# Kernel optimization log

Hardware: AMD Instinct MI355X
Metric: run time of the kernel (lower is better)

## Reference

```python
import jax, jax.numpy as jnp
from jax import lax

D_MODEL = 2048
BATCH = 4
SEQ = 2048
DEPTH = 2
DEC_BATCH = 128
DEC_SEQ = 8

N_MIXERS = 2
N_A_LAYERS = (DEPTH + 1) // 2
N_B_LAYERS = DEPTH // 2
TOK_WIDTH = 3 * D_MODEL // 4
MEM_WIDTH = D_MODEL - TOK_WIDTH
MEM_HEADS = 4
MEM_HEAD_DIM = MEM_WIDTH // MEM_HEADS
N_MEM = 256
A_HEAD_DIM = 64
A_HEADS = TOK_WIDTH // A_HEAD_DIM
A_DECAY_RANK = 96
A_ICLR_RANK = 96
A_GATE_RANK = 256
A_SPLITS = (TOK_WIDTH, 2 * TOK_WIDTH, 3 * TOK_WIDTH, 3 * TOK_WIDTH + A_DECAY_RANK, 3 * TOK_WIDTH + A_DECAY_RANK + A_ICLR_RANK)
A_PROJ = 3 * TOK_WIDTH + A_DECAY_RANK + A_ICLR_RANK + A_GATE_RANK
B_EXPAND = 128
B_HEADS = TOK_WIDTH // B_EXPAND
B_HEAD_V = TOK_WIDTH // B_HEADS
B_PROJ = 4 * TOK_WIDTH
CHUNK = 64
D_FF = 5632
CONV_W = 3
RMS_EPS = 1e-6
GN_EPS = 64e-5


def rmsnorm(x, g):
    xf = x.astype(jnp.float32)
    y = xf * lax.rsqrt(jnp.mean(xf * xf, axis=-1, keepdims=True) + RMS_EPS)
    return (y * g.astype(jnp.float32)).astype(x.dtype)


def memory_attend(q, mem_k, mem_v):
    s = jnp.einsum('bthd,bmhd->bhtm', q, mem_k).astype(jnp.float32) * (MEM_HEAD_DIM ** -0.5)
    p = jax.nn.softmax(s, axis=-1).astype(mem_v.dtype)
    o = jnp.einsum('bhtm,bmhd->bthd', p, mem_v)
    return o.reshape(q.shape[0], q.shape[1], MEM_WIDTH)


def rwkv7_mix(p, p_prev, s0, P, j):
    b, t, _ = p.shape
    f32 = jnp.float32
    xm = p + P['a_mu'][j] * (p_prev - p)
    r, k, v, xw, xa, xg = jnp.split(xm, A_SPLITS, axis=-1)
    w = -jax.nn.softplus(-(P['a_w0'][j] + jnp.tanh(xw) @ P['a_w2'][j])) - 0.5
    decay = jnp.exp(-jnp.exp(w.astype(f32)))
    a = jax.nn.sigmoid(P['a_a0'][j] + xa @ P['a_a2'][j])
    g = jax.nn.sigmoid(xg) @ P['a_g2'][j]
    heads = lambda z: z.astype(f32).reshape(b, t, A_HEADS, A_HEAD_DIM)
    kk = heads(k * P['a_k_k'][j])
    kk = kk * lax.rsqrt(jnp.maximum(jnp.sum(kk * kk, axis=-1, keepdims=True), 1e-24))
    k = k * (1.0 + (a - 1.0) * P['a_k_a'][j])
    r_h, k_h, v_h, a_h, d_h = heads(r), heads(k), heads(v), heads(a), heads(decay)

    def step(S, inp):
        r_t, k_t, v_t, kk_t, b_t, d_t = inp
        S = (S * d_t[:, :, None, :]
             - jnp.einsum('bhvk,bhk->bhv', S, kk_t)[..., None] * b_t[:, :, None, :]
             + v_t[..., None] * k_t[:, :, None, :])
        return S, jnp.einsum('bhvk,bhk->bhv', S, r_t)

    tm = lambda z: jnp.swapaxes(z, 0, 1)
    s_fin, y = lax.scan(step, s0.astype(f32), (tm(r_h), tm(k_h), tm(v_h), tm(kk), tm(kk * a_h), tm(d_h)))
    y = tm(y)
    mu = jnp.mean(y, axis=-1, keepdims=True)
    var = jnp.mean(jnp.square(y - mu), axis=-1, keepdims=True)
    yn = ((y - mu) * lax.rsqrt(var + GN_EPS)).reshape(b, t, TOK_WIDTH)
    yn = yn * P['a_ln_w'][j].astype(f32) + P['a_ln_b'][j].astype(f32)
    r_k = P['a_r_k'][j].astype(f32).reshape(A_HEADS, A_HEAD_DIM)
    bonus = (jnp.sum(r_h * k_h * r_k, axis=-1, keepdims=True) * v_h).reshape(b, t, TOK_WIDTH)
    out = (yn + bonus) * g.astype(f32)
    return out.astype(p.dtype), s_fin


def gla_chunked(q, k, v, log_f, s0):
    b, t, h, _ = q.shape
    vd = v.shape[-1]
    c = CHUNK if t % CHUNK == 0 else t
    n = t // c
    to_chunks = lambda z: z.astype(jnp.float32).reshape(b, n, c, h, z.shape[-1]).transpose(1, 0, 3, 2, 4)
    qc, kc, vc, gc = to_chunks(q), to_chunks(k), to_chunks(v), to_chunks(log_f)
    bc = jnp.cumsum(gc, axis=3)
    mask = jnp.tril(jnp.ones((c, c), dtype=bool))
    mid = (c - 1) // 2

    def step(S, inp):
        q_, k_, v_, b_ = inp
        m = b_[:, :, mid:mid + 1, :]
        att = jnp.einsum('bhtk,bhsk->bhts', q_ * jnp.exp(b_ - m), k_ * jnp.exp(m - b_))
        att = jnp.where(mask, att, 0.0)
        o = jnp.einsum('bhts,bhsv->bhtv', att, v_) + jnp.einsum('bhtk,bhkv->bhtv', q_ * jnp.exp(b_), S)
        b_last = b_[:, :, -1:, :]
        S = jnp.exp(b_last[:, :, 0, :])[..., None] * S + jnp.einsum('bhsk,bhsv->bhkv', k_ * jnp.exp(b_last - b_), v_)
        return S, o

    s_fin, o = lax.scan(step, s0.astype(jnp.float32), (qc, kc, vc, bc))
    o = o.transpose(1, 0, 3, 2, 4).reshape(b, t, h, vd)
    return o, s_fin


def hgrn2_mix(p, s0, lb, g_norm):
    b, t, _ = p.shape
    f32 = jnp.float32
    q, f, i, og = jnp.split(p, 4, axis=-1)
    fg = lb + (1.0 - lb) * jax.nn.sigmoid(f.astype(f32))
    heads = lambda z, d: z.astype(f32).reshape(b, t, B_HEADS, d)
    o, s_fin = gla_chunked(heads(jax.nn.silu(q), B_EXPAND), heads(1.0 - fg, B_EXPAND),
                           heads(i, B_HEAD_V), heads(jnp.log(fg), B_EXPAND), s0)
    o = rmsnorm(o, g_norm).reshape(b, t, TOK_WIDTH)
    out = o * jax.nn.silu(og.astype(f32))
    return out.astype(p.dtype), s_fin


def conv_ffn(h, buf, w_up, conv_w, conv_b, w_down):
    t = h.shape[1]
    a, v = jnp.split(h @ w_up, 2, axis=-1)
    a_ext = jnp.concatenate([buf.astype(a.dtype), a], axis=1)
    c = conv_b
    for tap in range(CONV_W):
        c = c + a_ext[:, tap:tap + t] * conv_w[tap]
    y = (jax.nn.gelu(c) * v) @ w_down
    return y, a_ext[:, t:]


def trunk(x, mem_k, mem_v, st_rwkv, st_shift, st_hgrn, st_conv, P):
    b, t, _ = x.shape
    lb_all = jnp.cumsum(jax.nn.softmax(P['b_lower_bounds'].astype(jnp.float32), axis=0), axis=0)
    lb_all = lb_all - lb_all[0]
    new_rwkv, new_shift, new_hgrn, new_conv = [], [], [], []
    for layer in range(DEPTH):
        j = layer // N_MIXERS
        h = rmsnorm(x, P['norm_mix'][layer])
        if layer % N_MIXERS == 0:
            h_ext = jnp.concatenate([st_shift[j][:, None, :].astype(h.dtype), h], axis=1)
            p_ext = h_ext @ P['a_w_in'][j]
            p = p_ext[:, 1:]
            tok, s_new = rwkv7_mix(p[..., MEM_WIDTH:], p_ext[:, :-1, MEM_WIDTH:], st_rwkv[j], P, j)
            new_rwkv.append(s_new)
            new_shift.append(h[:, -1])
            w_out = P['a_w_out'][j]
        else:
            p = h @ P['b_w_in'][j]
            tok, s_new = hgrn2_mix(p[..., MEM_WIDTH:], st_hgrn[j], lb_all[layer], P['b_g_norm'][j])
            new_hgrn.append(s_new)
            w_out = P['b_w_out'][j]
        q_mem = p[..., :MEM_WIDTH].reshape(b, t, MEM_HEADS, MEM_HEAD_DIM)
        mem_o = memory_attend(q_mem, mem_k[layer], mem_v[layer])
        x = x + jnp.concatenate([tok, mem_o.astype(tok.dtype)], axis=-1) @ w_out
        f, c_new = conv_ffn(rmsnorm(x, P['norm_ffn'][layer]), st_conv[layer], P['ffn_w_up'][layer],
                            P['ffn_conv_w'][layer], P['ffn_conv_b'][layer], P['ffn_w_down'][layer])
        new_conv.append(c_new)
        x = x + f
    return (rmsnorm(x, P['norm_final']), jnp.stack(new_rwkv), jnp.stack(new_shift),
            jnp.stack(new_hgrn), jnp.stack(new_conv))


def setup_inputs(seed: int = 0) -> dict:
    key = jax.random.key(seed)
    ks = iter(jax.random.split(key, 48))
    nrm = lambda shape, scale=1.0: jax.random.normal(next(ks), shape, jnp.float32) * scale
    uni = lambda shape, lo, hi: jax.random.uniform(next(ks), shape, jnp.float32, lo, hi)
    D = D_MODEL
    return {
        'x_prompt': nrm((BATCH, SEQ, D)),
        'x_sample': nrm((DEC_BATCH, DEC_SEQ, D)),
        'mem_prompt': nrm((BATCH, N_MEM, D)),
        'cache_mem_k': nrm((DEPTH, DEC_BATCH, N_MEM, MEM_HEADS, MEM_HEAD_DIM)),
        'cache_mem_v': nrm((DEPTH, DEC_BATCH, N_MEM, MEM_HEADS, MEM_HEAD_DIM)),
        'state_rwkv': nrm((N_A_LAYERS, DEC_BATCH, A_HEADS, A_HEAD_DIM, A_HEAD_DIM), 0.3),
        'state_shift': nrm((N_A_LAYERS, DEC_BATCH, D)),
        'state_hgrn': nrm((N_B_LAYERS, DEC_BATCH, B_HEADS, B_EXPAND, B_HEAD_V), 0.3),
        'state_conv': nrm((DEPTH, DEC_BATCH, CONV_W - 1, D_FF)),
        'norm_mix': 1.0 + nrm((DEPTH, D), 0.02),
        'norm_ffn': 1.0 + nrm((DEPTH, D), 0.02),
        'norm_final': 1.0 + nrm((D,), 0.02),
        'mem_norm': 1.0 + nrm((DEPTH, D), 0.02),
        'w_mem_kv': nrm((DEPTH, D, 2 * MEM_WIDTH), D ** -0.5),
        'a_w_in': nrm((N_A_LAYERS, D, MEM_WIDTH + A_PROJ), D ** -0.5),
        'a_mu': uni((N_A_LAYERS, A_PROJ), 0.0, 1.0),
        'a_w0': uni((N_A_LAYERS, TOK_WIDTH), -5.0, 0.0),
        'a_w2': nrm((N_A_LAYERS, A_DECAY_RANK, TOK_WIDTH), 0.1 * A_DECAY_RANK ** -0.5),
        'a_a0': nrm((N_A_LAYERS, TOK_WIDTH), 0.1),
        'a_a2': nrm((N_A_LAYERS, A_ICLR_RANK, TOK_WIDTH), 0.1 * A_ICLR_RANK ** -0.5),
        'a_g2': nrm((N_A_LAYERS, A_GATE_RANK, TOK_WIDTH), A_GATE_RANK ** -0.5),
        'a_k_k': 0.85 + nrm((N_A_LAYERS, TOK_WIDTH), 0.05),
        'a_k_a': 1.0 + nrm((N_A_LAYERS, TOK_WIDTH), 0.05),
        'a_r_k': nrm((N_A_LAYERS, TOK_WIDTH), 0.1),
        'a_ln_w': 1.0 + nrm((N_A_LAYERS, TOK_WIDTH), 0.02),
        'a_ln_b': nrm((N_A_LAYERS, TOK_WIDTH), 0.02),
        'a_w_out': nrm((N_A_LAYERS, D, D), D ** -0.5),
        'b_w_in': nrm((N_B_LAYERS, D, MEM_WIDTH + B_PROJ), D ** -0.5),
        'b_lower_bounds': nrm((DEPTH, TOK_WIDTH), 0.1),
        'b_g_norm': 1.0 + nrm((N_B_LAYERS, B_HEAD_V), 0.02),
        'b_w_out': nrm((N_B_LAYERS, D, D), D ** -0.5),
        'ffn_w_up': nrm((DEPTH, D, 2 * D_FF), D ** -0.5),
        'ffn_conv_w': nrm((DEPTH, CONV_W, D_FF), CONV_W ** -0.5),
        'ffn_conv_b': nrm((DEPTH, D_FF), 0.02),
        'ffn_w_down': nrm((DEPTH, D_FF, D), D_FF ** -0.5),
    }


def reference(x_prompt, x_sample, mem_prompt, cache_mem_k, cache_mem_v, state_rwkv, state_shift,
              state_hgrn, state_conv, norm_mix, norm_ffn, norm_final, mem_norm, w_mem_kv,
              a_w_in, a_mu, a_w0, a_w2, a_a0, a_a2, a_g2, a_k_k, a_k_a, a_r_k, a_ln_w, a_ln_b, a_w_out,
              b_w_in, b_lower_bounds, b_g_norm, b_w_out, ffn_w_up, ffn_conv_w, ffn_conv_b, ffn_w_down):
    P = dict(norm_mix=norm_mix, norm_ffn=norm_ffn, norm_final=norm_final,
             a_w_in=a_w_in, a_mu=a_mu, a_w0=a_w0, a_w2=a_w2, a_a0=a_a0, a_a2=a_a2, a_g2=a_g2,
             a_k_k=a_k_k, a_k_a=a_k_a, a_r_k=a_r_k, a_ln_w=a_ln_w, a_ln_b=a_ln_b, a_w_out=a_w_out,
# ... rest of the reference not shown
```

## Files before the change

### kernel.hip

```cpp
#include <hip/hip_runtime.h>
#include <hip/hip_bf16.h>
#include <hip/hip_cooperative_groups.h>
#include <cstdio>
namespace cg = cooperative_groups;

typedef unsigned short u16;
using bf16x8 = __attribute__((ext_vector_type(8))) short;
using f32x4 = __attribute__((ext_vector_type(4))) float;
using u16x4 = __attribute__((ext_vector_type(4))) unsigned short;

#define NTHREADS 512
#define SHM_BYTES 147456

constexpr int D = 2048, MP = 8192, MS = 1024, MT = 9216, SEQ = 2048;
constexpr int TOKW = 1536, MEMW = 512, NMEM = 256;
constexpr int APROJ = 5056, AIN_N = 5568, AIN_NP = 5632, BIN_N = 6656;
constexpr int DFF = 5632, DFF2 = 11264;
constexpr int MA0 = 9472;
constexpr int LORA_K = 512, LORA_N = 4608;

constexpr long O_YP = 0, O_YS = 16777216, O_MK = 18874368, O_MV = 19922944, O_RP = 20971520, O_RS = 21364736,
               O_SP = 33947648, O_SS = 33955840, O_HP = 34217984, O_HS = 35004416, O_CP = 60170240, O_CS = 60260352;

constexpr size_t WS_AIN = 0;
// ... 702 lines not shown
    dst[8] = *(const f32x4*)(Ls + 256);                                              \
    dst[9] = *(const f32x4*)(Ls + 260);                                              \
    dst##v = L[(s)*328 + 320 + rl];                                                  \
  }
#define LDRK(dst, s)                                                                 \
  {                                                                                  \
    const float* Ls = L + (s)*328 + kq * 8;                                          \
    dst[0] = *(const f32x4*)(Ls);                                                    \
    dst[1] = *(const f32x4*)(Ls + 4);                                                \
    dst[2] = *(const f32x4*)(Ls + 64);                                               \
    dst[3] = *(const f32x4*)(Ls + 68);                                               \
    dst[4] = *(const f32x4*)(Ls + 192);                                              \
    dst[5] = *(const f32x4*)(Ls + 196);                                              \
  }
#define STEP(cur, s)                                                                 \
  {                                                                                  \
    LDRK(RK, s);                                                                     \
    float sa = 0.f;                                                                  \
    _Pragma("unroll") for (int i = 0; i < 4; ++i) sa += S[i] * cur[4][i] + S[4 + i] * cur[5][i]; \
    sa = red8(sa);                                                                   \
    float v = cur##v;                                                                \
    float y = 0.f;                                                                   \
    _Pragma("unroll") for (int i = 0; i < 4; ++i) {                                  \
      S[i] = S[i] * cur[8][i] - sa * RK[4][i] + v * RK[2][i];                       \
      S[4 + i] = S[4 + i] * cur[9][i] - sa * RK[5][i] + v * RK[3][i];               \
      y += S[i] * RK[0][i] + S[4 + i] * RK[1][i];                                    \
    }                                                                                \
    ys[s] = red8(y);                                                                 \
  }
#define CHUNK(n, t0)                                                   \
  {                                                                    \
    ST8(gr##n, 0); ST8(gk##n, 1); ST8(gkk##n, 2); ST8(gb##n, 3); \
    *(f32x4*)(L + (lane >> 4) * 328 + 256 + (lane & 15) * 4) = gda##n; \
    *(f32x4*)(L + ((lane >> 4) + 4) * 328 + 256 + (lane & 15) * 4) = gdb##n; \
    L[ss * 328 + 320 + (lane & 7)] = bf2f(gv##n); \
    __builtin_amdgcn_wave_barrier(); \
    if (t0 + 16 < T) { LOADCH(n, t0 + 16); } \
    f32x4 A[10], B[10], RK[6]; \
    float Av, Bv; \
    float ys[8]; \
    __builtin_amdgcn_sched_barrier(0); LDSTEP(A, 0); \
    LDSTEP(B, 1); STEP(A, 0); __builtin_amdgcn_sched_barrier(0); \
    LDSTEP(A, 2); STEP(B, 1); __builtin_amdgcn_sched_barrier(0); \
    LDSTEP(B, 3); STEP(A, 2); __builtin_amdgcn_sched_barrier(0); \
    LDSTEP(A, 4); STEP(B, 3); __builtin_amdgcn_sched_barrier(0); \
    LDSTEP(B, 5); STEP(A, 4); __builtin_amdgcn_sched_barrier(0); \
    LDSTEP(A, 6); STEP(B, 5); __builtin_amdgcn_sched_barrier(0); \
    LDSTEP(B, 7); STEP(A, 6); __builtin_amdgcn_sched_barrier(0); \
    STEP(B, 7); \
    float yo = ys[0]; \
    _Pragma("unroll") for (int s = 1; s < 8; ++s) yo = (kq == s) ? ys[s] : yo; \
    Y[(size_t)(row0 + t0 + kq) * TOKW + hb + row] = yo; \
    __builtin_amdgcn_wave_barrier(); \
  }
  LOADCH(0, 0);
  if (T > 8) { LOADCH(1, 8); }
  for (int tb = 0; tb < T; tb += 16) {
    { const int t0 = tb; CHUNK(0, t0) }
    if (tb + 8 < T) { const int t0 = tb + 8; CHUNK(1, t0) }
  }
#undef CHUNK
#undef LOADCH
#undef ST8
#undef LDSTEP
#undef LDRK
#undef STEP
  float* so = (sample ? p.out + O_RS : p.out + O_RP) + (((size_t)(b * 24 + h) * 64 + row) * 64 + kq * 8);
  *(f32x4*)so = (f32x4){S[0], S[1], S[2], S[3]};
  *(f32x4*)(so + 4) = (f32x4){S[4], S[5], S[6], S[7]};
}

__device__ __forceinline__ void hgrn_seq(const Params& p, int b, int h, bool sample, char* shm, int wv) {
  const u16* P = (const u16*)(p.ws + WS_P);
  float* O = (float*)(p.ws + WS_Y);
  float* lq = (float*)shm;
  float* lf = lq + 1024;
  float* li = lf + 1024;
  float* part = li + 1024;
  int tid = ltid(wv), v = tid & 127, kq = tid >> 7;
  int row0, T;
  if (sample) { row0 = MP + b * 8; T = 8; } else { row0 = b * SEQ; T = SEQ; }
  float S[32];
  if (sample) {
    const float* sp = p.st_hgrn + ((size_t)(b * 12 + h) * 128 + kq * 32) * 128 + v;
#pragma unroll
    for (int i = 0; i < 32; ++i) S[i] = sp[(size_t)i * 128];
  } else {
#pragma unroll
    for (int i = 0; i < 32; ++i) S[i] = 0.f;
  }
  for (int t0 = 0; t0 < T; t0 += 8) {
    __syncthreads();
#pragma unroll
    for (int e = 0; e < 6; ++e) {
      int idx = tid + 512 * e;
      int arr = idx >> 10, s = (idx >> 7) & 7, c = idx & 127;
      float val = bf2f(P[(size_t)(row0 + t0 + s) * BIN_N + MEMW + arr * TOKW + h * 128 + c]);
      if (arr == 1) val = __expf(val);
      lq[idx] = val;
    }
    __syncthreads();
#pragma unroll 1
    for (int s = 0; s < 8; ++s) {
      float vv = li[s * 128 + v];
      float o = 0.f;
      const float* fq_ = lf + s * 128 + kq * 32;
      const float* qq_ = lq + s * 128 + kq * 32;
#pragma unroll
      for (int i4 = 0; i4 < 8; ++i4) {
        f32x4 f4 = *(const f32x4*)(fq_ + i4 * 4);
        f32x4 q4 = *(const f32x4*)(qq_ + i4 * 4);
#pragma unroll
        for (int j = 0; j < 4; ++j) {
          float f = f4[j];
          float sn = f * S[i4 * 4 + j] + (1.f - f) * vv;
          S[i4 * 4 + j] = sn;
          o += q4[j] * sn;
        }
      }
      part[(kq * 8 + s) * 128 + v] = o;
    }
    __syncthreads();
#pragma unroll
    for (int e = 0; e < 2; ++e) {
      int idx = tid + 512 * e;
      int s = idx >> 7, c = idx & 127;
      float o = part[idx] + part[1024 + idx] + part[2048 + idx] + part[3072 + idx];
      O[(size_t)(row0 + t0 + s) * TOKW + h * 128 + c] = o;
    }
  }
  float* so = (sample ? p.out + O_HS : p.out + O_HP) + ((size_t)(b * 12 + h) * 128 + kq * 32) * 128 + v;
#pragma unroll
  for (int i = 0; i < 32; ++i) {
    *so = S[i];
    so += 128;
    asm volatile("" : "+v"(so));
  }
}


__device__ __forceinline__ float fast_sigmoid(float x) { return __builtin_amdgcn_rcpf(1.f + __expf(-x)); }

__device__ __forceinline__ void hgrn_prompt_mfma(const Params& p, int b, int h, char* shm, int wv) {
  const u16* P = (const u16*)(p.ws + WS_P);
  float* O = (float*)(p.ws + WS_Y);
  u16* Qe = (u16*)shm;
  u16* Kd = Qe + 64 * 136;
  u16* Kdt = Kd + 64 * 136;
  u16* Vt = Kdt + 128 * 72;
  u16* Pt = Vt + 128 * 72;
  u16* St = Pt + 64 * 72;
  float* tot = (float*)(St + 128 * 136);
  float* eb = tot + 1024;
  const int tid = ltid(wv), lane = tid & 63, w = wv;
  const int fr = lane & 15, fq = lane >> 4;
  const int c0 = lane * 2;
  const int row0 = b * SEQ;
  float lb0, lb1;
  {
    int cc = h * 128 + c0;
    lb0 = 1.f / (1.f + __expf(p.b_lb[cc] - p.b_lb[TOKW + cc]));
    lb1 = 1.f / (1.f + __expf(p.b_lb[cc + 1] - p.b_lb[TOKW + cc + 1]));
  }
  unsigned rq[8], rf[8], ri[8];
#define LOADRAW(t0)                                                                        \
  _Pragma("unroll") for (int i = 0; i < 8; ++i) {                                          \
    const u16* bp = P + (size_t)(row0 + (t0) + w * 8 + i) * BIN_N + MEMW + h * 128 + c0;   \
    rq[i] = *(const unsigned*)(bp);                                                        \
    rf[i] = *(const unsigned*)(bp + TOKW);                                                 \
    ri[i] = *(const unsigned*)(bp + 2 * TOKW);                                             \
  }
  f32x4 S[8];
#pragma unroll
  for (int i = 0; i < 8; ++i) S[i] = (f32x4){0.f, 0.f, 0.f, 0.f};
  LOADRAW(0);
  __syncthreads();
#pragma unroll 1
  for (int chunk = 0; chunk < 32; ++chunk) {
    const int t0 = chunk * 64;
    float qs0[8], qs1[8], om0[8], om1[8], cs0[8], cs1[8];
    float run0 = 0.f, run1 = 0.f;
    bf16x8 v0, v1;
#pragma unroll
    for (int i = 0; i < 8; ++i) {
      float q0 = __uint_as_float(rq[i] << 16), q1 = __uint_as_float(rq[i] & 0xffff0000u);
      float f0 = __uint_as_float(rf[i] << 16), f1 = __uint_as_float(rf[i] & 0xffff0000u);
      qs0[i] = q0;
      qs1[i] = q1;
      float g0 = __expf(f0);
      float g1 = __expf(f1);
      run0 += f0; run1 += f1;
      cs0[i] = run0; cs1[i] = run1;
      om0[i] = 1.f - g0; om1[i] = 1.f - g1;
      v0[i] = (short)(ri[i] & 0xffffu);
      v1[i] = (short)(ri[i] >> 16);
    }
    tot[w * 128 + c0] = run0;
    tot[w * 128 + c0 + 1] = run1;
    *(bf16x8*)(Vt + c0 * 72 + w * 8) = v0;
    *(bf16x8*)(Vt + (c0 + 1) * 72 + w * 8) = v1;
    __syncthreads();
    float pre0 = 0.f, pre1 = 0.f, bl0 = 0.f, bl1 = 0.f;
#pragma unroll
    for (int ww = 0; ww < 8; ++ww) {
      float a0 = tot[ww * 128 + c0], a1 = tot[ww * 128 + c0 + 1];
      if (ww < w) { pre0 += a0; pre1 += a1; }
      bl0 += a0; bl1 += a1;
    }
    bf16x8 kt0, kt1;
#pragma unroll
    for (int i = 0; i < 8; ++i) {
      float bc0 = pre0 + cs0[i], bc1 = pre1 + cs1[i];
      float qe0 = qs0[i] * __expf(bc0), qe1 = qs1[i] * __expf(bc1);
      float kd0 = om0[i] * __expf(-bc0), kd1 = om1[i] * __expf(-bc1);
      u16 k0b = f2bf(kd0), k1b = f2bf(kd1);
      *(unsigned*)(Qe + (w * 8 + i) * 136 + c0) = (unsigned)f2bf(qe0) | ((unsigned)f2bf(qe1) << 16);
      *(unsigned*)(Kd + (w * 8 + i) * 136 + c0) = (unsigned)k0b | ((unsigned)k1b << 16);
      kt0[i] = (short)k0b; kt1[i] = (short)k1b;
    }
    *(bf16x8*)(Kdt + c0 * 72 + w * 8) = kt0;
    *(bf16x8*)(Kdt + (c0 + 1) * 72 + w * 8) = kt1;
    if (w == 0) { eb[c0] = __expf(bl0); eb[c0 + 1] = __expf(bl1); }
    __syncthreads();
    if (chunk + 1 < 32) { LOADRAW(t0 + 64); }
#pragma unroll
    for (int e = 0; e < 2; ++e) {
      int id = w * 2 + e, st = id >> 2, tt = id & 3;
      u16x4 outv = {0, 0, 0, 0};
      if (st <= tt) {
        f32x4 a = {0.f, 0.f, 0.f, 0.f};
#pragma unroll
        for (int ks = 0; ks < 4; ++ks) {
          bf16x8 ka = *(const bf16x8*)(Kd + (st * 16 + fr) * 136 + ks * 32 + fq * 8);
          bf16x8 qb = *(const bf16x8*)(Qe + (tt * 16 + fr) * 136 + ks * 32 + fq * 8);
          a = __builtin_amdgcn_mfma_f32_16x16x32_bf16(ka, qb, a, 0, 0, 0);
        }
#pragma unroll
        for (int j = 0; j < 4; ++j) {
          float val = a[j];
          if (st == tt && fq * 4 + j > fr) val = 0.f;
          outv[j] = f2bf(val);
        }
      }
      *(u16x4*)(Pt + (tt * 16 + fr) * 72 + st * 16 + fq * 4) = outv;
    }
    __syncthreads();
    f32x4 oa[4];
#pragma unroll
    for (int tt = 0; tt < 4; ++tt) oa[tt] = (f32x4){0.f, 0.f, 0.f, 0.f};
#pragma unroll
    for (int sl = 0; sl < 2; ++sl) {
      bf16x8 va = *(const bf16x8*)(Vt + (w * 16 + fr) * 72 + sl * 32 + fq * 8);
#pragma unroll
      for (int tt = 0; tt < 4; ++tt) {
        bf16x8 pb = *(const bf16x8*)(Pt + (tt * 16 + fr) * 72 + sl * 32 + fq * 8);
        oa[tt] = __builtin_amdgcn_mfma_f32_16x16x32_bf16(va, pb, oa[tt], 0, 0, 0);
      }
    }
    if (chunk > 0) {
#pragma unroll
      for (int ks = 0; ks < 4; ++ks) {
        bf16x8 sa = *(const bf16x8*)(St + (w * 16 + fr) * 136 + ks * 32 + fq * 8);
#pragma unroll
        for (int tt = 0; tt < 4; ++tt) {
          bf16x8 qb = *(const bf16x8*)(Qe + (tt * 16 + fr) * 136 + ks * 32 + fq * 8);
          oa[tt] = __builtin_amdgcn_mfma_f32_16x16x32_bf16(sa, qb, oa[tt], 0, 0, 0);
        }
      }
    }
#pragma unroll
    for (int tt = 0; tt < 4; ++tt)
      *(f32x4*)(O + (size_t)(row0 + t0 + tt * 16 + fr) * TOKW + h * 128 + w * 16 + fq * 4) = oa[tt];
#pragma unroll
    for (int sl = 0; sl < 2; ++sl) {
      bf16x8 ka = *(const bf16x8*)(Kdt + (w * 16 + fr) * 72 + sl * 32 + fq * 8);
#pragma unroll
      for (int vt = 0; vt < 8; ++vt) {
        bf16x8 vb = *(const bf16x8*)(Vt + (vt * 16 + fr) * 72 + sl * 32 + fq * 8);
        S[vt] = __builtin_amdgcn_mfma_f32_16x16x32_bf16(ka, vb, S[vt], 0, 0, 0);
      }
    }
    {
      f32x4 e4 = *(const f32x4*)(eb + w * 16 + fq * 4);
#pragma unroll
      for (int vt = 0; vt < 8; ++vt) S[vt] *= e4;
    }
    __syncthreads();
#pragma unroll
    for (int vt = 0; vt < 8; ++vt) {
      u16x4 o;
      o[0] = f2bf(S[vt][0]); o[1] = f2bf(S[vt][1]); o[2] = f2bf(S[vt][2]); o[3] = f2bf(S[vt][3]);
      *(u16x4*)(St + (vt * 16 + fr) * 136 + w * 16 + fq * 4) = o;
    }
  }
#undef LOADRAW
  float* so = p.out + O_HP + (size_t)(b * 12 + h) * 128 * 128;
#pragma unroll
  for (int vt = 0; vt < 8; ++vt)
#pragma unroll
    for (int j = 0; j < 4; ++j) so[(size_t)(w * 16 + fq * 4 + j) * 128 + vt * 16 + fr] = S[vt][j];
  __syncthreads();
}

__device__ __forceinline__ void gemm_phase(int ph, char* shm, int wv) {
  const int T2 = (MA0 / BM) * (AIN_NP / BM);
  int total;
  if (ph == 1) total = T2 + 32;
  else if (ph == 3) total = (MT / BM) * (LORA_N / BM);
  else if (ph == 9 || ph == 17) total = 37 * (DFF2 / BM);
  else if (ph == 13) total = (MT / BM) * (BIN_N / BM);
  else total = 256 + 128;
  for (int t = blockIdx.x; t < total; t += gridDim.x) {
    char* ws;
    {
      Params p2;
      load_params(p2);
      ws = p2.ws;
    }
    const u16* A; const u16* Bt; int M, N, K;
    int lt = t;
    int nt = 32;
    if (ph == 1) {
      if (t < T2) {
        A = (const u16*)(ws + WS_H); Bt = (const u16*)(ws + WS_AIN); M = MA0; N = AIN_NP; K = D;
      } else {
        int l = (t - T2) >> 4; lt = (t - T2) & 15;
        A = (const u16*)(ws + WS_MH) + (size_t)l * 1024 * D; Bt = (const u16*)(ws + WS_KV) + (size_t)l * 1024 * D;
        M = 1024; N = 1024; K = D;
      }
    } else if (ph == 3) {
      A = (const u16*)(ws + WS_LA); Bt = (const u16*)(ws + WS_LORA); M = MT; N = LORA_N; K = LORA_K;
      {
        const int nN_ = LORA_N / BM, nM_ = MT / BM, nwg_ = nM_ * nN_;
        int w_ = t;
        { int q = nwg_ / NXCD, r = nwg_ % NXCD, xcd = w_ % NXCD, off = w_ / NXCD; w_ = (xcd < r ? xcd * (q + 1) : r * (q + 1) + (xcd - r) * q) + off; }
        int nig_ = WGM * nN_, gid_ = w_ / nig_, fm_ = gid_ * WGM, gsz_ = min(nM_ - fm_, WGM);
        int pn_ = (w_ % nig_) / gsz_;
        int blk_ = (pn_ * BM) / TOKW;
        int kofs = blk_ == 0 ? 0 : (blk_ == 1 ? 64 : 192);
        nt = blk_ == 2 ? 4 : 2;
        A += kofs; Bt += kofs;
      }
    } else if (ph == 7 || ph == 15) {
      A = (const u16*)(ws + WS_TM); Bt = (const u16*)(ws + (ph == 7 ? WS_AOUT : WS_BOUT)); M = MT; N = D; K = D;
      if (t >= 256) { const int j = t - 256; lt = 256 + (j >> 2); nt = 8; A += (j & 3) * 8 * BK; Bt += (j & 3) * 8 * BK; }
    } else if (ph == 9 || ph == 17) {
      int layer = ph == 9 ? 0 : 1;
      A = (const u16*)(ws + WS_H); Bt = (const u16*)(ws + WS_UP) + (size_t)layer * DFF2 * D; M = 37 * BM; N = DFF2; K = D;
    } else if (ph == 11 || ph == 19) {
      int layer = ph == 11 ? 0 : 1;
      A = (const u16*)(ws + WS_U); Bt = (const u16*)(ws + WS_DN) + (size_t)layer * D * DFF; M = MT; N = D; K = DFF; nt = DFF / BK;
      if (t >= 256) { const int j = t - 256; lt = 256 + (j >> 2); nt = 22; A += (j & 3) * 22 * BK; Bt += (j & 3) * 22 * BK; }
    } else {
      A = (const u16*)(ws + WS_H); Bt = (const u16*)(ws + WS_BIN); M = MT; N = BIN_N; K = D;
    }
    gemm_tile(A, Bt, M, N, K, lt, ph, t, (u16*)shm, wv, nt);
  }
  {
    int r0 = -1;
    if (ph == 9) r0 = 92;
    else if (ph == 11) r0 = 128;
    else if (ph == 13) r0 = 168;
    if (r0 >= 0 && (int)blockIdx.x >= r0) {
      Params p2;
      load_params(p2);
      char* ws = p2.ws;
      float* tile = (float*)shm;
      const int st = blockIdx.x - r0;
      int g = (int)gridDim.x - r0;
      asm volatile("" : "+s"(g));
      __syncthreads();
      if (ph == 9) {
        transpose_job(p2.b_w_in, D, BIN_N, BIN_N, (u16*)(ws + WS_BIN), tile, st, g, wv, p2.norm_mix + D);
        transpose_job(p2.b_w_out, D, D, D, (u16*)(ws + WS_BOUT), tile, (st + 64) % g, g, wv);
        transpose_job(p2.ffn_w_down, DFF, D, D, (u16*)(ws + WS_DN), tile, (st + 100) % g, g, wv);
      } else if (ph == 11) {
        transpose_job(p2.ffn_w_up + (size_t)D * DFF2, D, DFF2, DFF2, (u16*)(ws + WS_UP) + (size_t)DFF2 * D, tile, st, g, wv, p2.norm_ffn + D, 1);
      } else {
        transpose_job(p2.ffn_w_down + (size_t)DFF * D, DFF, D, D, (u16*)(ws + WS_DN) + (size_t)D * DFF, tile, st, g, wv);
      }
    }
  }
}

constexpr int NPHASE = 17;

__device__ __forceinline__ void run_phase(const Params& p, int ph, char* shm, int wv) {
#define PH_TID const int tid = ltid(wv), lane = tid & 63, wid = tid >> 6; const int gw = blockIdx.x * 8 + wid, nw = gridDim.x * 8; (void)tid; (void)lane; (void)gw; (void)nw;
#define GTID ((size_t)blockIdx.x * NTHREADS + tid)
#define GTHREADS ((size_t)gridDim.x * NTHREADS)
  char* ws = p.ws;
  u16* H = (u16*)(ws + WS_H);
  u16* PB = (u16*)(ws + WS_P);
  float* X = (float*)(ws + WS_X);
  u16* TM = (u16*)(ws + WS_TM);
  switch (ph) {
    case 0: {
      PH_TID
      float* tile = (float*)shm;
      {
        const int g = gridDim.x, bx = blockIdx.x;
        transpose_job(p.a_w_in, D, AIN_N, AIN_NP, (u16*)(ws + WS_AIN), tile, bx, g, wv);
        transpose_job(p.w_mem_kv, D, 1024, 1024, (u16*)(ws + WS_KV), tile, (bx + 40) % g, g, wv);
        transpose_job(p.w_mem_kv + (size_t)D * 1024, D, 1024, 1024, (u16*)(ws + WS_KV) + (size_t)1024 * D, tile, (bx + 80) % g, g, wv);
        transpose_job(p.a_w_out, D, D, D, (u16*)(ws + WS_AOUT), tile, (bx + 160) % g, g, wv);
      }
      for (size_t i = GTID; i < (size_t)3 * MT; i += GTHREADS) ((float*)(ws + WS_SS))[i] = 0.f;
      for (size_t i = GTID; i < 4 * 32; i += GTHREADS) ((int*)(ws + WS_FLAG))[i] = 0;
      u16* WL = (u16*)(ws + WS_LORA);
      for (size_t i = GTID; i < (size_t)LORA_N * LORA_K; i += GTHREADS) {
        int n = (int)(i >> 9), k = (int)(i & 511);
        float v = 0.f;
        if (n < TOKW) { if (k < 96) v = p.a_w2[(size_t)k * TOKW + n]; }
        else if (n < 2 * TOKW) { if (k >= 96 && k < 192) v = p.a_a2[(size_t)(k - 96) * TOKW + (n - TOKW)]; }
        else { if (k >= 192 && k < 448) v = p.a_g2[(size_t)(k - 192) * TOKW + (n - 2 * TOKW)]; }
        WL[i] = f2bf(v);
      }
      for (int r = gw; r < MA0 + 2048; r += nw) {
        if (r < MT) {
          const float* src = r < MP ? p.x_prompt + (size_t)r * D : p.x_sample + (size_t)(r - MP) * D;
          float* df = nullptr;
          if (r < MP) { if ((r & (SEQ - 1)) == SEQ - 1) df = p.out + O_SP + (size_t)(r >> 11) * D; }
          else { int s = r - MP; if ((s & 7) == 7) df = p.out + O_SS + (size_t)(s >> 3) * D; }
          norm_row_wave(src, p.norm_mix, H + (size_t)r * D, df, lane);
        } else if (r < MT + 128) {
          const float* src = p.st_shift + (size_t)(r - MT) * D;
#pragma unroll
          for (int i = 0; i < 8; ++i) {
            f32x4 v = ((const f32x4*)src)[lane + 64 * i];
            u16x4 ob; ob[0] = f2bf(v[0]); ob[1] = f2bf(v[1]); ob[2] = f2bf(v[2]); ob[3] = f2bf(v[3]);
            ((u16x4*)(H + (size_t)r * D))[lane + 64 * i] = ob;
          }
        } else if (r < MA0) {
          u16x4 z = {0, 0, 0, 0};
#pragma unroll
          for (int i = 0; i < 8; ++i) ((u16x4*)(H + (size_t)r * D))[lane + 64 * i] = z;
        } else {
          int m = r - MA0, l = m >> 10, mr = m & 1023;
          norm_row_wave(p.mem_prompt + (size_t)mr * D, p.mem_norm + (size_t)l * D,
                        (u16*)(ws + WS_MH) + (size_t)m * D, nullptr, lane);
        }
      }
    } break;

    case 2: {
      PH_TID
      u16* LA = (u16*)(ws + WS_LA);
      for (size_t i = GTID; i < (size_t)MT * 64; i += GTHREADS) {
        const int row = (int)(i >> 6), j8 = (int)(i & 63) * 8;
        bf16x8 ob;
        if (j8 < 448) {
          const int col = MEMW + 4608 + j8;
          const bf16x8 pc = *(const bf16x8*)(PB + (size_t)row * AIN_NP + col);
          const int pr = prev_row(row);
          bf16x8 pp = {0, 0, 0, 0, 0, 0, 0, 0};
          if (pr >= 0) pp = *(const bf16x8*)(PB + (size_t)pr * AIN_NP + col);
          const f32x4 m0 = *(const f32x4*)(p.a_mu + 4608 + j8), m1 = *(const f32x4*)(p.a_mu + 4608 + j8 + 4);
#pragma unroll
          for (int e = 0; e < 8; ++e) {
            float c = bf2f((u16)pc[e]), q = bf2f((u16)pp[e]);
            float mu = e < 4 ? m0[e & 3] : m1[e & 3];
            float xm = c + mu * (q - c);
            float val;
            if (j8 < 96) val = 1.f - 2.f * __builtin_amdgcn_rcpf(1.f + __expf(2.f * xm));
            else if (j8 < 192) val = xm;
            else val = __builtin_amdgcn_rcpf(1.f + __expf(-xm));
            ob[e] = (short)f2bf(val);
          }
        } else {
          ob = (bf16x8){0, 0, 0, 0, 0, 0, 0, 0};
        }
        *(bf16x8*)(LA + (size_t)row * LORA_K + j8) = ob;
      }
    } break;

    case 4: {
      PH_TID
      const u16* LOA = (const u16*)(ws + WS_LOA);
      u16 *SR = (u16*)(ws + WS_SCR), *SK = (u16*)(ws + WS_SCK), *SV = (u16*)(ws + WS_SCV), *SKK = (u16*)(ws + WS_SCKK),
          *SBB = (u16*)(ws + WS_SCB);
      float* BONS = (float*)(ws + WS_BONS);
      const int hl = lane >> 5, l2 = (lane & 31) * 2;
      const int nseg = nw / 12, hp = gw % 12, seg = gw / 12;
      if (seg < nseg) {
        const int rps = (MT + nseg - 1) / nseg;
        const int rbeg = seg * rps, rend = min(rbeg + rps, MT);
        const int h = hp * 2 + hl, c = h * 64 + l2;
        const float2 mur = *(const float2*)(p.a_mu + c), muk = *(const float2*)(p.a_mu + TOKW + c), muv = *(const float2*)(p.a_mu + 2 * TOKW + c);
        const float2 kkw = *(const float2*)(p.a_k_k + c), kaw = *(const float2*)(p.a_k_a + c), rkw = *(const float2*)(p.a_r_k + c);
        const u16* pcb = PB + MEMW + c;
        unsigned pr_ = 0, pk_ = 0, pv_ = 0;
        unsigned nr = 0, nk = 0, nv = 0, na = 0;
        if (rbeg < rend) {
          const u16* q_ = pcb + (size_t)rbeg * AIN_NP;
          nr = *(const unsigned*)q_; nk = *(const unsigned*)(q_ + TOKW); nv = *(const unsigned*)(q_ + 2 * TOKW);
          na = *(const unsigned*)(LOA + (size_t)rbeg * TOKW + c);
          int pr = prev_row(rbeg);
          if (pr >= 0) { const u16* pp_ = pcb + (size_t)pr * AIN_NP; pr_ = *(const unsigned*)pp_; pk_ = *(const unsigned*)(pp_ + TOKW); pv_ = *(const unsigned*)(pp_ + 2 * TOKW); }
        }
        for (int row = rbeg; row < rend; ++row) {
          const unsigned ur = nr, uk = nk, uv = nv, ua = na;
          if (row + 1 < rend) {
            const u16* q_ = pcb + (size_t)(row + 1) * AIN_NP;
            nr = *(const unsigned*)q_; nk = *(const unsigned*)(q_ + TOKW); nv = *(const unsigned*)(q_ + 2 * TOKW);
            na = *(const unsigned*)(LOA + (size_t)(row + 1) * TOKW + c);
          }
          float r0 = bflo(ur), r1 = bfhi(ur), k0 = bflo(uk), k1 = bfhi(uk), v0 = bflo(uv), v1 = bfhi(uv);
          r0 += mur.x * (bflo(pr_) - r0); r1 += mur.y * (bfhi(pr_) - r1);
          k0 += muk.x * (bflo(pk_) - k0); k1 += muk.y * (bfhi(pk_) - k1);
          v0 += muv.x * (bflo(pv_) - v0); v1 += muv.y * (bfhi(pv_) - v1);
          {
            int prn = prev_row(row + 1);
            if (prn == row) { pr_ = ur; pk_ = uk; pv_ = uv; }
            else if (prn < 0) { pr_ = 0; pk_ = 0; pv_ = 0; }
            else if (row + 1 < rend) { const u16* pp_ = pcb + (size_t)prn * AIN_NP; pr_ = *(const unsigned*)pp_; pk_ = *(const unsigned*)(pp_ + TOKW); pv_ = *(const unsigned*)(pp_ + 2 * TOKW); }
          }
          float a0 = bflo(ua), a1 = bfhi(ua);
          float kk0 = k0 * kkw.x, kk1 = k1 * kkw.y;
          float ss = half_sum(kk0 * kk0 + kk1 * kk1);
          float rn = rsqrtf(fmaxf(ss, 1e-24f));
          kk0 *= rn; kk1 *= rn;
          float k20 = k0 * (1.f + (a0 - 1.f) * kaw.x), k21 = k1 * (1.f + (a1 - 1.f) * kaw.y);
          float bon = half_sum(r0 * k20 * rkw.x + r1 * k21 * rkw.y);
          size_t o = (size_t)row * TOKW + c;
          *(unsigned*)(SR + o) = pack2(r0, r1);
          *(unsigned*)(SK + o) = pack2(k20, k21);
          *(unsigned*)(SV + o) = pack2(v0, v1);
          *(unsigned*)(SKK + o) = pack2(kk0, kk1);
          *(unsigned*)(SBB + o) = pack2(kk0 * a0, kk1 * a1);
          if ((lane & 31) == 0) BONS[(size_t)row * 24 + h] = bon;
        }
      }
    } break;
    case 5: {
      PH_TID
      const int NSB = 192;
      const int lane5 = ltid(wv) & 63;
      float* L = (float*)shm + wv * (8 * 328);
      const int NSU = 3072 * 8;
      if ((int)blockIdx.x < NSB) {
        if (wv < 4) {
          int u = blockIdx.x * 4 + wv;
          __builtin_amdgcn_s_setprio(3);
          if (u < 768) rwkv_scan_unit(p, u >> 3, u & 7, false, L, lane5);
          __builtin_amdgcn_s_setprio(0);
        } else {
          for (int u = blockIdx.x * 4 + (wv - 4); u < 15360; u += NSB * 4) rwkv_scan_unit(p, u >> 3, u & 7, true, L, lane5);
        }
      } else {
        int nb_ = (int)gridDim.x - NSB; asm volatile("" : "+s"(nb_));
        attn_phase(p, 0, AIN_NP, shm, wv, blockIdx.x - NSB, nb_);
        __syncthreads();
        for (int u = 15360 + ((int)blockIdx.x - NSB) * 8 + wv; u < NSU; u += nb_ * 8) rwkv_scan_unit(p, u >> 3, u & 7, true, L, lane5);
        __syncthreads();
        transpose_job(p.ffn_w_up, D, DFF2, DFF2, (u16*)(ws + WS_UP), (float*)shm, blockIdx.x - NSB, nb_, wv, p.norm_ffn, 1);
      }
    } break;
    case 6: {
      PH_TID
      const float* Y = (const float*)(ws + WS_Y);
      const u16* SV = (const u16*)(ws + WS_SCV);
      const u16* LOG_ = (const u16*)(ws + WS_LOG);
      const float* BONS = (const float*)(ws + WS_BONS);
      const int hl = lane >> 5, l2 = (lane & 31) * 2;
      const int nseg = nw / 12, hp = gw % 12, seg = gw / 12;
      if (seg < nseg) {
        const int rps = (MT + nseg - 1) / nseg;
        const int rbeg = seg * rps, rend = min(rbeg + rps, MT);
        const int h = hp * 2 + hl, c = h * 64 + l2;
        const float2 lw = *(const float2*)(p.a_ln_w + c), lbb = *(const float2*)(p.a_ln_b + c);
        float2 ny = {0.f, 0.f}; unsigned nv = 0, ng = 0; float nb = 0.f;
        if (rbeg < rend) {
          size_t o = (size_t)rbeg * TOKW + c;
          ny = *(const float2*)(Y + o); nv = *(const unsigned*)(SV + o); ng = *(const unsigned*)(LOG_ + o); nb = BONS[(size_t)rbeg * 24 + h];
        }
        for (int row = rbeg; row < rend; ++row) {
          const float2 y = ny; const unsigned uv = nv, ug = ng; const float bs = nb;
          if (row + 1 < rend) {
            size_t o = (size_t)(row + 1) * TOKW + c;
            ny = *(const float2*)(Y + o); nv = *(const unsigned*)(SV + o); ng = *(const unsigned*)(LOG_ + o); nb = BONS[(size_t)(row + 1) * 24 + h];
          }
          float mu = half_sum(y.x + y.y) * (1.f / 64.f);
          float d0 = y.x - mu, d1 = y.y - mu;
          float var = half_sum(d0 * d0 + d1 * d1) * (1.f / 64.f);
          float rs = rsqrtf(var + 64e-5f);
          float o0 = (d0 * rs * lw.x + lbb.x + bs * bflo(uv)) * bflo(ug);
          float o1 = (d1 * rs * lw.y + lbb.y + bs * bfhi(uv)) * bfhi(ug);
          *(unsigned*)(TM + (size_t)row * D + c) = pack2(o0, o1);
        }
      }
    } break;

    case 8: case 16: {
      PH_TID
      int layer = ph == 8 ? 0 : 1;
      norm_tokens(X, X + (size_t)MP * D, p.norm_ffn + (size_t)layer * D, H, nullptr, nullptr, wv);
    } break;

    case 10: case 18: {
      PH_TID
      int layer = ph == 10 ? 0 : 1;
      const u16* AV = (const u16*)(ws + WS_AV);
      u16* U = (u16*)(ws + WS_U);
      const float* cw = p.ffn_conv_w + (size_t)layer * 3 * DFF;
      const float* cb = p.ffn_conv_b + (size_t)layer * DFF;
      const float* sc = p.st_conv + (size_t)layer * 128 * 2 * DFF;
      const int NCG = DFF / 8;
      for (size_t i = GTID; i < (size_t)(MT / 8) * NCG; i += GTHREADS) {
        int rg = (int)(i / NCG), c = (int)(i % NCG) * 8;
        int row0 = rg * 8;
        bool smp = row0 >= MP;
        int t0 = smp ? 0 : (row0 & (SEQ - 1));
        float w0[8], w1[8], w2[8], bb[8], am1[8], am2[8];
#pragma unroll
        for (int j = 0; j < 8; ++j) {
          w0[j] = cw[c + j]; w1[j] = cw[DFF + c + j]; w2[j] = cw[2 * DFF + c + j]; bb[j] = cb[c + j];
          am1[j] = 0.f; am2[j] = 0.f;
        }
        if (smp) {
          int b = (row0 - MP) >> 3;
#pragma unroll
          for (int j = 0; j < 8; ++j) { am2[j] = sc[((size_t)b * 2 + 0) * DFF + c + j]; am1[j] = sc[((size_t)b * 2 + 1) * DFF + c + j]; }
        } else if (t0 > 0) {
          int rm1 = row0 - 1, rm2 = row0 - 2;
          asm volatile("" : "+v"(rm1), "+v"(rm2));
          bf16x8 x1 = *(const bf16x8*)(AV + (size_t)rm1 * DFF2 + c);
          bf16x8 x2 = *(const bf16x8*)(AV + (size_t)rm2 * DFF2 + c);
#pragma unroll
          for (int j = 0; j < 8; ++j) { am1[j] = bf2f((u16)x1[j]); am2[j] = bf2f((u16)x2[j]); }
        }
#pragma unroll
        for (int r = 0; r < 8; ++r) {
          bf16x8 xa = *(const bf16x8*)(AV + (size_t)(row0 + r) * DFF2 + c);
          bf16x8 xv = *(const bf16x8*)(AV + (size_t)(row0 + r) * DFF2 + DFF + c);
          bf16x8 ob;
#pragma unroll
          for (int j = 0; j < 8; ++j) {
            float a = bf2f((u16)xa[j]);
            float cv = bb[j] + am2[j] * w0[j] + am1[j] * w1[j] + a * w2[j];
            float u2 = 1.5957691216057308f * (cv + 0.044715f * cv * cv * cv);
            float g = cv * __builtin_amdgcn_rcpf(1.f + __expf(-u2));
            ob[j] = (short)f2bf(g * bf2f((u16)xv[j]));
            am2[j] = am1[j]; am1[j] = a;
          }
          *(bf16x8*)(U + (size_t)(row0 + r) * DFF + c) = ob;
        }
      }
    } break;

    case 12: {
      PH_TID
      norm_tokens(X, X + (size_t)MP * D, p.norm_mix + D, H, nullptr, nullptr, wv);
    } break;

    case 14: {
      PH_TID
      if (blockIdx.x < 48) {
        hgrn_prompt_mfma(p, blockIdx.x / 12, blockIdx.x % 12, shm, wv);
      } else {
        int nb_ = (int)gridDim.x - 48; asm volatile("" : "+s"(nb_));
        for (int c = blockIdx.x - 48; c < 128 * 12; c += nb_) hgrn_seq(p, c / 12, c % 12, true, shm, wv);
        __syncthreads();
        attn_phase(p, 1, BIN_N, shm, wv, blockIdx.x - 48, nb_);
      }
    } break;
    case 20: {
      PH_TID
      const float* O = (const float*)(ws + WS_Y);
      const int nseg = nw / 12, h = gw % 12, seg = gw / 12;
      if (seg < nseg) {
        const int rps = (MT + nseg - 1) / nseg;
        const int rbeg = seg * rps, rend = min(rbeg + rps, MT);
        const int c0 = h * 128 + lane * 2;
        const float gn0 = p.b_g_norm[lane * 2], gn1 = p.b_g_norm[lane * 2 + 1];
        float2 no = {0.f, 0.f}; unsigned ng = 0;
        if (rbeg < rend) { no = *(const float2*)(O + (size_t)rbeg * TOKW + c0); ng = *(const unsigned*)(PB + (size_t)rbeg * BIN_N + MEMW + 3 * TOKW + c0); }
        for (int row = rbeg; row < rend; ++row) {
          const float2 o = no; const unsigned ug = ng;
          if (row + 1 < rend) { no = *(const float2*)(O + (size_t)(row + 1) * TOKW + c0); ng = *(const unsigned*)(PB + (size_t)(row + 1) * BIN_N + MEMW + 3 * TOKW + c0); }
          float ss = wave_sum(o.x * o.x + o.y * o.y);
          float sc = rsqrtf(ss * (1.f / 128.f) + 1e-6f);
          float g0 = bflo(ug), g1 = bfhi(ug);
          float r0 = o.x * sc * gn0 * (g0 * sigmoidf_(g0));
          float r1 = o.y * sc * gn1 * (g1 * sigmoidf_(g1));
          *(unsigned*)(TM + (size_t)row * D + c0) = pack2(r0, r1);
        }
      }
    } break;
    case 21: {
      PH_TID
      for (int row = gw; row < MT; row += 2 * nw) {
        const int row2 = row + nw;
        const bool has2 = row2 < MT;
        const float* s1 = X + (size_t)row * D;
        const float* s2 = X + (size_t)(has2 ? row2 : row) * D;
        f32x4 v[8], u[8];
        float ss1 = 0.f, ss2 = 0.f;
#pragma unroll
        for (int i = 0; i < 8; ++i) { v[i] = ((const f32x4*)s1)[lane + 64 * i]; u[i] = ((const f32x4*)s2)[lane + 64 * i]; }
#pragma unroll
        for (int i = 0; i < 8; ++i) {
          ss1 += v[i][0] * v[i][0] + v[i][1] * v[i][1] + v[i][2] * v[i][2] + v[i][3] * v[i][3];
          ss2 += u[i][0] * u[i][0] + u[i][1] * u[i][1] + u[i][2] * u[i][2] + u[i][3] * u[i][3];
        }
        ss1 = wave_sum(ss1); ss2 = wave_sum(ss2);
        const float sc1 = rsqrtf(ss1 * (1.f / 2048.f) + 1e-6f), sc2 = rsqrtf(ss2 * (1.f / 2048.f) + 1e-6f);
        float* d1 = row < MP ? p.out + O_YP + (size_t)row * D : p.out + O_YS + (size_t)(row - MP) * D;
        float* d2 = row2 < MP ? p.out + O_YP + (size_t)row2 * D : p.out + O_YS + (size_t)(row2 - MP) * D;
#pragma unroll
        for (int i = 0; i < 8; ++i) {
          const f32x4 gg = ((const f32x4*)p.norm_final)[lane + 64 * i];
          __builtin_nontemporal_store(v[i] * sc1 * gg, (f32x4*)d1 + lane + 64 * i);
          if (has2) __builtin_nontemporal_store(u[i] * sc2 * gg, (f32x4*)d2 + lane + 64 * i);
        }
      }
    } break;
    default: break;
  }
}


#define XB_TMO      128
#define XB_XCNT(j)  (256  + 64 * (j))
#define XB_XSUB(j)  (1280 + 64 * (j))
#define XB_XGEN(j)  (2304 + 64 * (j))
#define XB_TOP      3328
#define XB_TOPGEN   3392
#define XCD_BAR_WORDS 3456
#define XB_SPIN_CAP (1u << 22)
#define LAS __attribute__((address_space(3)))
__device__ __forceinline__ unsigned xb_ld(unsigned* p) { return __hip_atomic_load(p, __ATOMIC_RELAXED, __HIP_MEMORY_SCOPE_AGENT); }
__device__ __forceinline__ unsigned xb_add(unsigned* p, unsigned v) { return __hip_atomic_fetch_add(p, v, __ATOMIC_RELAXED, __HIP_MEMORY_SCOPE_AGENT); }
__device__ __forceinline__ unsigned xb_xcc_id() { return (unsigned)__builtin_amdgcn_s_getreg((3 << 11) | 20) & 0xFu; }
#define XB_SPIN(cond, bar) do { unsigned _sp = 0; while (cond) { __builtin_amdgcn_s_sleep(1); \
    if ((++_sp & 255u) == 0u) { if (xb_ld(&(bar)[XB_TMO])) break; if (_sp > XB_SPIN_CAP) { atomicAdd(&(bar)[XB_TMO], 1u); break; } } } } while (0)

__device__ __forceinline__ void xcd_barrier_complete(unsigned* bar, unsigned x, unsigned& nloc, unsigned& nx) {
  const unsigned G = gridDim.x * gridDim.y * gridDim.z;
  unsigned sum, cnt, mine, sp = 0u;
  for (;;) {
    sum = 0u; cnt = 0u; mine = 0u;
#pragma unroll
    for (unsigned j = 0; j < 16; ++j) { const unsigned c = xb_ld(&bar[XB_XCNT(j)]); sum += c; cnt += (c > 0u) ? 1u : 0u; mine = (j == x) ? c : mine; }
    if (sum == G) break;
    __builtin_amdgcn_s_sleep(1);
    if ((++sp & 255u) == 0u) { if (xb_ld(&bar[XB_TMO])) break; if (sp > XB_SPIN_CAP) { atomicAdd(&bar[XB_TMO], 1u); break; } }
  }
  nloc = mine > 0u ? mine : 1u; nx = cnt > 0u ? cnt : 1u;
}

__device__ __forceinline__ void xcd_barrier(unsigned* bar, volatile LAS unsigned* st) {
  asm volatile("s_waitcnt vmcnt(0)" ::: "memory");
  __syncthreads();
  if (threadIdx.x == 0) {
    const unsigned x = xb_xcc_id();
    __builtin_amdgcn_s_waitcnt(0);
    unsigned nloc = st[0], nx = st[1];
    if (nloc == 0u) { xcd_barrier_complete(bar, x, nloc, nx); st[0] = nloc; st[1] = nx; }
    const unsigned old = xb_add(&bar[XB_XSUB(x)], 1u);
    const unsigned gen = old / nloc;
    if (old + 1u == (gen + 1u) * nloc) {
      __builtin_amdgcn_fence(__ATOMIC_RELEASE, "agent");
      asm volatile("s_waitcnt vmcnt(0)" ::: "memory");
      const unsigned og = xb_add(&bar[XB_TOP], 1u);
      const unsigned tg = og / nx;
      if (og + 1u == (tg + 1u) * nx) xb_add(&bar[XB_TOPGEN], 1u);
      else XB_SPIN(xb_ld(&bar[XB_TOPGEN]) == tg, bar);
      __builtin_amdgcn_fence(__ATOMIC_ACQUIRE, "agent");
      xb_add(&bar[XB_XGEN(x)], 1u);
      asm volatile("s_waitcnt vmcnt(0)" ::: "memory");
    } else {
      XB_SPIN(xb_ld(&bar[XB_XGEN(x)]) == gen, bar);
      __builtin_amdgcn_fence(__ATOMIC_ACQUIRE, "agent");
      asm volatile("s_waitcnt vmcnt(0)" ::: "memory");
    }
  }
  __syncthreads();
}

__constant__ int kOrder[NPHASE] = {0, 1, 2, 3, 4, 5, 6, 7, 9, 11, 13, 14, 20, 15, 17, 19, 21};

__global__ void __launch_bounds__(NTHREADS) mega_kernel(Params p_arg, int ph_begin, int ph_end, int coop) {
  extern __shared__ __attribute__((aligned(16))) char shm[];
  __shared__ uint4 xb_words;
  if (threadIdx.x == 0) {
    xb_words = make_uint4(0u, 0u, 0u, 0u);
    (void)xb_add(&((unsigned*)(p_arg.ws + WS_BAR))[XB_XCNT(xb_xcc_id())], 1u);
  }
  __syncthreads();
  int wv = __builtin_amdgcn_readfirstlane((int)(threadIdx.x >> 6));
  asm volatile("" : "+s"(wv));
  for (int i = ph_begin; i < ph_end; ++i) {
#if defined(__HIP_DEVICE_COMPILE__)
    Params p;
    load_params(p);
#else
    Params p = p_arg;
#endif
    int ph = kOrder[i];
    bool isg = (ph == 1) | (ph == 3) | (ph == 7) | (ph == 15) | (ph == 9) | (ph == 17) | (ph == 11) | (ph == 19) | (ph == 13);
    if (isg) gemm_phase(ph, shm, wv); else run_phase(p, ph, shm, wv);
    if (coop && i + 1 < ph_end) {
      if (coop == 2) {
        cg::this_grid().sync();
      } else {
        Params pb;
        load_params(pb);
        xcd_barrier((unsigned*)(pb.ws + WS_BAR), (volatile LAS unsigned*)&xb_words);
      }
    }
  }
}

extern "C" void kernel_launch(void* const* d_in, const int* in_sizes, int n_in, void* d_out, int out_size, void* d_ws,
                              size_t ws_size, hipStream_t stream) {
  static int grid_blocks = 0;
  if (!grid_blocks) {
    int dev = 0, cus = 0, per_cu = 0;
    hipGetDevice(&dev);
    hipDeviceGetAttribute(&cus, hipDeviceAttributeMultiprocessorCount, dev);
    hipFuncSetAttribute((const void*)mega_kernel, hipFuncAttributeMaxDynamicSharedMemorySize, SHM_BYTES);
    hipOccupancyMaxActiveBlocksPerMultiprocessor(&per_cu, mega_kernel, NTHREADS, SHM_BYTES);
    if (per_cu < 1) per_cu = 1;
    grid_blocks = cus * per_cu;
    if (grid_blocks > 256) grid_blocks = 256;
// ... 19 lines not shown
```

Before: 3.238 ms.

## Fuse HGRN2 prompt output norm and gate into the chunked MFMA scan

The HGRN2 prompt scan now computes each output row's per-head RMS norm through a cross-wave shared-memory reduction and applies the swish gate in place. It writes bf16 results straight to the token-mixer buffer instead of storing fp32 outputs for a later pass. Phase 20 therefore only handles the decode rows, which removes a large fp32 write and re-read over the prompt rows. Separately, the wave priority boost around the prompt RWKV scan units is dropped. The fused path adds gate loads and a reduction inside the serial chunk loop, which could lengthen that critical path.

New measurement: 3.195 ms. No clear change (-1.3%).

```diff
diff --git a/kernel.hip b/kernel.hip
--- a/kernel.hip
+++ b/kernel.hip
@@ -878,6 +878,7 @@
   u16* St = Pt + 64 * 72;
   float* tot = (float*)(St + 128 * 136);
   float* eb = tot + 1024;
+  float* ssq = eb + 128;
   const int tid = ltid(wv), lane = tid & 63, w = wv;
   const int fr = lane & 15, fq = lane >> 4;
   const int c0 = lane * 2;
@@ -899,6 +900,8 @@
   f32x4 S[8];
 #pragma unroll
   for (int i = 0; i < 8; ++i) S[i] = (f32x4){0.f, 0.f, 0.f, 0.f};
+  const f32x4 gn4 = *(const f32x4*)(p.b_g_norm + w * 16 + fq * 4);
+  u16* TMo = (u16*)(p.ws + WS_TM);
   LOADRAW(0);
   __syncthreads();
 #pragma unroll 1
@@ -994,9 +997,15 @@
         }
       }
     }
-#pragma unroll
-    for (int tt = 0; tt < 4; ++tt)
-      *(f32x4*)(O + (size_t)(row0 + t0 + tt * 16 + fr) * TOKW + h * 128 + w * 16 + fq * 4) = oa[tt];
+    u16x4 og4[4];
+#pragma unroll
+    for (int tt = 0; tt < 4; ++tt) {
+      og4[tt] = *(const u16x4*)(P + (size_t)(row0 + t0 + tt * 16 + fr) * BIN_N + MEMW + 3 * TOKW + h * 128 + w * 16 + fq * 4);
+      float s = oa[tt][0] * oa[tt][0] + oa[tt][1] * oa[tt][1] + oa[tt][2] * oa[tt][2] + oa[tt][3] * oa[tt][3];
+      s += __int_as_float(__builtin_amdgcn_ds_bpermute((lane ^ 16) << 2, __float_as_int(s)));
+      s += __int_as_float(__builtin_amdgcn_ds_bpermute((lane ^ 32) << 2, __float_as_int(s)));
+      if (fq == 0) ssq[w * 64 + tt * 16 + fr] = s;
+    }
 #pragma unroll
     for (int sl = 0; sl < 2; ++sl) {
       bf16x8 ka = *(const bf16x8*)(Kdt + (w * 16 + fr) * 72 + sl * 32 + fq * 8);
@@ -1012,6 +1021,20 @@
       for (int vt = 0; vt < 8; ++vt) S[vt] *= e4;
     }
     __syncthreads();
+#pragma unroll
+    for (int tt = 0; tt < 4; ++tt) {
+      float tot_ss = 0.f;
+#pragma unroll
+      for (int ww = 0; ww < 8; ++ww) tot_ss += ssq[ww * 64 + tt * 16 + fr];
+      const float sc = rsqrtf(tot_ss * (1.f / 128.f) + 1e-6f);
+      u16x4 ob;
+#pragma unroll
+      for (int j = 0; j < 4; ++j) {
+        float g = bf2f(og4[tt][j]);
+        ob[j] = f2bf(oa[tt][j] * sc * gn4[j] * (g * __builtin_amdgcn_rcpf(1.f + __expf(-g))));
+      }
+      *(u16x4*)(TMo + (size_t)(row0 + t0 + tt * 16 + fr) * D + h * 128 + w * 16 + fq * 4) = ob;
+    }
 #pragma unroll
     for (int vt = 0; vt < 8; ++vt) {
       u16x4 o;
@@ -1267,9 +1290,7 @@
       if ((int)blockIdx.x < NSB) {
         if (wv < 4) {
           int u = blockIdx.x * 4 + wv;
-          __builtin_amdgcn_s_setprio(3);
           if (u < 768) rwkv_scan_unit(p, u >> 3, u & 7, false, L, lane5);
-          __builtin_amdgcn_s_setprio(0);
         } else {
           for (int u = blockIdx.x * 4 + (wv - 4); u < 15360; u += NSB * 4) rwkv_scan_unit(p, u >> 3, u & 7, true, L, lane5);
         }
@@ -1395,8 +1416,8 @@
       const float* O = (const float*)(ws + WS_Y);
       const int nseg = nw / 12, h = gw % 12, seg = gw / 12;
       if (seg < nseg) {
-        const int rps = (MT + nseg - 1) / nseg;
-        const int rbeg = seg * rps, rend = min(rbeg + rps, MT);
+        const int rps = (MS + nseg - 1) / nseg;
+        const int rbeg = MP + seg * rps, rend = min(rbeg + rps, MT);
         const int c0 = h * 128 + lane * 2;
         const float gn0 = p.b_g_norm[lane * 2], gn1 = p.b_g_norm[lane * 2 + 1];
         float2 no = {0.f, 0.f}; unsigned ng = 0;
```
